# Kernel tuning notes

Measured on AMD Instinct MI355X. Metric: run time of the kernel, lower is better.

The kernel has to match this reference:

```python
import math
import jax, jax.numpy as jnp
from jax import lax
import numpy as np

D_MODEL = 2048
BATCH = 4
SEQ = 2048
DEPTH = 2
DEC_BATCH = 128
DEC_SEQ = 4

D_PLE = 256
D_A = D_MODEL // 2
CONV_A = 3
H_B = 8
DK = 128
DV = 128
D_B = H_B * DV
CONV_B = 4
DELTA_CHUNK = 64
D_C = D_MODEL // 2
CHUNK_C = 128
G_C = 8
C_GROUP_DIM = D_C // G_C
D_FF = ((8 * D_MODEL // 3 + 127) // 128) * 128
CONV_F = 3
N_BRANCH = 3
DEEPNORM_ALPHA = (2 * DEPTH) ** 0.25
DEEPNORM_BETA = (8 * DEPTH) ** -0.25
LN_EPS = 1e-5
RMS_EPS = 1e-6
SPLIT_SIZES = (D_A, D_A, D_A, 3 * D_B, D_B, H_B, H_B, D_C, D_C, N_BRANCH * D_MODEL)
N_IN = sum(SPLIT_SIZES)


def layer_norm(x, g, b):
    xf = x.astype(jnp.float32)
    mu = jnp.mean(xf, -1, keepdims=True)
    xc = xf - mu
    var = jnp.mean(xc * xc, -1, keepdims=True)
    y = xc * lax.rsqrt(var + LN_EPS) * g.astype(jnp.float32) + b.astype(jnp.float32)
    return y.astype(x.dtype)


def rms_norm_f32(x, g):
    xf = x.astype(jnp.float32)
    return xf * lax.rsqrt(jnp.mean(xf * xf, -1, keepdims=True) + RMS_EPS) * g.astype(jnp.float32)


def l2_normalize(t):
    return t * lax.rsqrt(jnp.sum(t * t, -1, keepdims=True) + RMS_EPS)


def split_cols(t, sizes):
    offs = np.cumsum(np.array(sizes))[:-1].tolist()
    return jnp.split(t, offs, axis=-1)


def causal_dwconv(x, hist, w):
    width = w.shape[0]
    L = x.shape[1]
    xf = jnp.concatenate([hist, x], axis=1)
    out = xf[:, 0:L] * w[0]
    for j in range(1, width):
        out = out + xf[:, j:j + L] * w[j]
    return out, xf[:, xf.shape[1] - (width - 1):]


def gated_delta_rule(q, k, v, g, beta, s0):
    Bn, L, H, _ = q.shape
    C = min(DELTA_CHUNK, L)
    pad = (-L) % C
    n_chunks = (L + pad) // C

    def prep(t):
        t = jnp.pad(t, [(0, 0), (0, pad)] + [(0, 0)] * (t.ndim - 2))
        t = t.reshape((Bn, n_chunks, C) + t.shape[2:])
        return jnp.transpose(t, (1, 0, 3, 2) + tuple(range(4, t.ndim)))

    qc, kc, vc, gc, bc = prep(q), prep(k), prep(v), prep(g), prep(beta)
    gcum = jnp.cumsum(gc, axis=-1)
    idx = jnp.arange(C)
    causal = idx[:, None] >= idx[None, :]
    strict = idx[:, None] > idx[None, :]
    decay = jnp.exp(jnp.where(causal, gcum[..., :, None] - gcum[..., None, :], -jnp.inf))
    kb = kc * bc[..., None]
    vb = vc * bc[..., None]
    lmat = jnp.where(strict, jnp.einsum('nbhcd,nbhed->nbhce', kb, kc) * decay, 0.0)
    eye = jnp.eye(C, dtype=jnp.float32)
    tmat = lax.linalg.triangular_solve(eye + lmat, jnp.broadcast_to(eye, lmat.shape),
                                       left_side=True, lower=True, unit_diagonal=True)
    u = jnp.einsum('nbhce,nbhef->nbhcf', tmat, vb)
    w = jnp.einsum('nbhce,nbhed->nbhcd', tmat, kb * jnp.exp(gcum)[..., None])
    qk = jnp.einsum('nbhcd,nbhed->nbhce', qc, kc) * decay
    q_dec = qc * jnp.exp(gcum)[..., None]
    k_dec = kc * jnp.exp(gcum[..., -1:] - gcum)[..., None]
    g_last = jnp.exp(gcum[..., -1])

    def step(s, xs):
        u_n, w_n, qk_n, qd_n, kd_n, gl_n = xs
        v_new = u_n - jnp.einsum('bhcd,bhde->bhce', w_n, s)
        o_n = jnp.einsum('bhcd,bhde->bhce', qd_n, s) + jnp.einsum('bhce,bhef->bhcf', qk_n, v_new)
        s = s * gl_n[..., None, None] + jnp.einsum('bhcd,bhce->bhde', kd_n, v_new)
        return s, o_n

    s_fin, o = lax.scan(step, s0, (u, w, qk, q_dec, k_dec, g_last))
    o = jnp.transpose(o, (1, 0, 3, 2, 4)).reshape(Bn, n_chunks * C, H, DV)[:, :L]
    return o, s_fin


def chunk_spatial_mix(v, w_s, b_s):
    Bn, L, _ = v.shape
    pad = (-L) % CHUNK_C
    vp = jnp.pad(v, ((0, 0), (0, pad), (0, 0))).reshape(Bn, -1, CHUNK_C, G_C, C_GROUP_DIM)
    tri = jnp.tril(jnp.ones((CHUNK_C, CHUNK_C), dtype=bool))
    wm = jnp.where(tri, w_s, 0.0)
    mixed = jnp.einsum('gts,bnsgc->bntgc', wm, vp) + jnp.transpose(b_s)[None, None, :, :, None]
    return mixed.reshape(Bn, -1, D_C)[:, :L]


def layer_step(x, p, hist_a, hist_qkv, s_delta, hist_f,
               w_in, conv_a_w, w_a_out, conv_b_w, a_log, dt_bias, norm_b_g, w_b_out,
               ln_c_g, ln_c_b, w_s, b_s, w_c_out, w_o, ln1_g, ln1_b,
               w_up, conv_f_w, w_down, w_pe, w_pg, ln2_g, ln2_b):
    Bn, L, _ = x.shape
    proj = x @ w_in
    a_h, a_bg, a_cg, qkv, z, beta_raw, dec_raw, c_u, c_v, gates = split_cols(proj, SPLIT_SIZES)

    conv_a, new_hist_a = causal_dwconv(a_cg * a_h, hist_a, conv_a_w)
    out_a = (a_bg * conv_a) @ w_a_out

    qkv_c, new_hist_qkv = causal_dwconv(qkv, hist_qkv, conv_b_w)
    qkv_c = jax.nn.silu(qkv_c).astype(jnp.float32)
    q, k, v = jnp.split(qkv_c, 3, axis=-1)
    q = l2_normalize(q.reshape(Bn, L, H_B, DK)) * (DK ** -0.5)
    k = l2_normalize(k.reshape(Bn, L, H_B, DK))
    v = v.reshape(Bn, L, H_B, DV)
    beta = jax.nn.sigmoid(beta_raw.astype(jnp.float32))
    g = -jnp.exp(a_log.astype(jnp.float32)) * jax.nn.softplus(dec_raw.astype(jnp.float32) + dt_bias.astype(jnp.float32))
    o, new_s = gated_delta_rule(q, k, v, g, beta, s_delta.astype(jnp.float32))
    zf = z.astype(jnp.float32).reshape(Bn, L, H_B, DV)
    o = (rms_norm_f32(o, norm_b_g) * jax.nn.silu(zf)).astype(x.dtype)
    out_b = o.reshape(Bn, L, D_B) @ w_b_out

    u_c = jax.nn.gelu(c_u)
    v_c = layer_norm(jax.nn.gelu(c_v), ln_c_g, ln_c_b)
    out_c = (u_c * chunk_spatial_mix(v_c, w_s, b_s)) @ w_c_out

    gts = jax.nn.sigmoid(gates).reshape(Bn, L, N_BRANCH, D_MODEL)
    merged = gts[:, :, 0] * out_a + gts[:, :, 1] * out_b + gts[:, :, 2] * out_c
    x = layer_norm(DEEPNORM_ALPHA * x + merged @ w_o, ln1_g, ln1_b)

    hg, hu = jnp.split(x @ w_up, 2, axis=-1)
    hg_c, new_hist_f = causal_dwconv(hg, hist_f, conv_f_w)
    ffn = (jax.nn.silu(hg_c) * hu) @ w_down
    ple = jax.nn.sigmoid(x @ w_pg) * (p @ w_pe)
    x = layer_norm(DEEPNORM_ALPHA * x + ffn + ple, ln2_g, ln2_b)
    return x, new_hist_a, new_hist_qkv, new_s.astype(s_delta.dtype), new_hist_f, v_c


def setup_inputs(seed: int = 0) -> dict:
    key = jax.random.key(seed)
    ks = iter(jax.random.split(key, 48))
    f32 = jnp.float32

    def nrm(shape, scale):
        return jax.random.normal(next(ks), shape, f32) * scale

    x_prompt = nrm((BATCH, SEQ, D_MODEL), 1.0)
    x_sample = nrm((DEC_BATCH, DEC_SEQ, D_MODEL), 1.0)
    state_conv_a = nrm((DEPTH, DEC_BATCH, CONV_A - 1, D_A), 1.0)
    state_conv_qkv = nrm((DEPTH, DEC_BATCH, CONV_B - 1, 3 * D_B), 1.0)
    state_delta = nrm((DEPTH, DEC_BATCH, H_B, DK, DV), 0.5)
    state_conv_ffn = nrm((DEPTH, DEC_BATCH, CONV_F - 1, D_FF), 1.0)
    p_prompt = nrm((DEPTH, BATCH, SEQ, D_PLE), 1.0)
    p_sample = nrm((DEPTH, DEC_BATCH, DEC_SEQ, D_PLE), 1.0)
    ln_in_g = 1.0 + nrm((D_MODEL,), 0.02)
    ln_in_b = nrm((D_MODEL,), 0.02)
    w_in = nrm((DEPTH, D_MODEL, N_IN), D_MODEL ** -0.5)
    conv_a_w = nrm((DEPTH, CONV_A, D_A), CONV_A ** -0.5)
    w_a_out = nrm((DEPTH, D_A, D_MODEL), D_A ** -0.5)
    conv_b_w = nrm((DEPTH, CONV_B, 3 * D_B), CONV_B ** -0.5)
    a_log = jnp.log(jax.random.uniform(next(ks), (DEPTH, H_B), f32, 1.0, 16.0))
    dt = jnp.exp(jax.random.uniform(next(ks), (DEPTH, H_B), f32, math.log(1e-3), math.log(1e-1)))
    dt_bias = dt + jnp.log(-jnp.expm1(-dt))
    norm_b_g = 1.0 + nrm((DEPTH, DV), 0.02)
    w_b_out = nrm((DEPTH, D_B, D_MODEL), D_B ** -0.5)
    ln_c_g = 1.0 + nrm((DEPTH, D_C), 0.02)
    ln_c_b = nrm((DEPTH, D_C), 0.02)
    w_s = nrm((DEPTH, G_C, CHUNK_C, CHUNK_C), CHUNK_C ** -0.5)
    b_s = 1.0 + nrm((DEPTH, G_C, CHUNK_C), 0.1)
    w_c_out = nrm((DEPTH, D_C, D_MODEL), D_C ** -0.5)
    w_o = nrm((DEPTH, D_MODEL, D_MODEL), D_MODEL ** -0.5 * DEEPNORM_BETA)
    ln1_g = 1.0 + nrm((DEPTH, D_MODEL), 0.02)
    ln1_b = nrm((DEPTH, D_MODEL), 0.02)
    w_up = nrm((DEPTH, D_MODEL, 2 * D_FF), D_MODEL ** -0.5)
    conv_f_w = nrm((DEPTH, CONV_F, D_FF), CONV_F ** -0.5)
    w_down = nrm((DEPTH, D_FF, D_MODEL), D_FF ** -0.5 * DEEPNORM_BETA)
    w_pe = nrm((DEPTH, D_PLE, D_MODEL), D_PLE ** -0.5 * DEEPNORM_BETA)
    w_pg = nrm((DEPTH, D_MODEL, D_MODEL), D_MODEL ** -0.5)
    ln2_g = 1.0 + nrm((DEPTH, D_MODEL), 0.02)
    ln2_b = nrm((DEPTH, D_MODEL), 0.02)
    return {
        'x_prompt': x_prompt, 'x_sample': x_sample,
        'state_conv_a': state_conv_a, 'state_conv_qkv': state_conv_qkv,
        'state_delta': state_delta, 'state_conv_ffn': state_conv_ffn,
        'p_prompt': p_prompt, 'p_sample': p_sample,
        'ln_in_g': ln_in_g, 'ln_in_b': ln_in_b,
        'w_in': w_in, 'conv_a_w': conv_a_w, 'w_a_out': w_a_out,
        'conv_b_w': conv_b_w, 'a_log': a_log, 'dt_bias': dt_bias, 'norm_b_g': norm_b_g, 'w_b_out': w_b_out,
        'ln_c_g': ln_c_g, 'ln_c_b': ln_c_b, 'w_s': w_s, 'b_s': b_s, 'w_c_out': w_c_out,
        'w_o': w_o, 'ln1_g': ln1_g, 'ln1_b': ln1_b,
        'w_up': w_up, 'conv_f_w': conv_f_w, 'w_down': w_down,
        'w_pe': w_pe, 'w_pg': w_pg, 'ln2_g': ln2_g, 'ln2_b': ln2_b,
    }


def reference(x_prompt, x_sample, state_conv_a, state_conv_qkv, state_delta, state_conv_ffn,
# ... rest of the reference not shown
```

## Files before the change

### kernel.hip

```cpp
#include <hip/hip_runtime.h>
#include <hip/hip_cooperative_groups.h>
#include <cstdio>
#include <cstdint>
namespace cg = cooperative_groups;

#define LAS __attribute__((address_space(3)))
typedef unsigned short bf16_t;
typedef short bf16x8 __attribute__((ext_vector_type(8)));
typedef float f32x4 __attribute__((ext_vector_type(4)));
typedef unsigned u32x4 __attribute__((ext_vector_type(4)));
typedef unsigned u32x2 __attribute__((ext_vector_type(2)));

constexpr int DM = 2048, NBP = 4, SEQ = 2048, NBS = 128, DSQ = 4;
constexpr int MP = NBP * SEQ, MS = NBS * DSQ, MT = MP + MS;
constexpr int DPLE = 256, DA = 1024, HB = 8, DB = 1024, DC = 1024, DFF = 5504, NIN = 15376;
constexpr int NV1 = 61 * 256, NV4 = 2 * DFF + DM;
constexpr float ALPHA = 1.41421356237f, LN_EPS = 1e-5f, RMS_EPS = 1e-6f;

constexpr size_t OUT_YP = 0, OUT_YS = OUT_YP + (size_t)MP * DM, OUT_CAP = OUT_YS + (size_t)MS * DM, OUT_CQP = OUT_CAP + 2 * 4 * 2 * 1024,
                 OUT_DP = OUT_CQP + 2 * 4 * 3 * 3072, OUT_CFP = OUT_DP + 2 * 4 * 8 * 16384, OUT_CAS = OUT_CFP + 2 * 4 * 2 * 5504,
                 OUT_CQS = OUT_CAS + 2 * 128 * 2 * 1024, OUT_DS = OUT_CQS + 2 * 128 * 3 * 3072, OUT_CFS = OUT_DS + (size_t)2 * 128 * 8 * 16384,
                 OUT_VS = OUT_CFS + 2 * 128 * 2 * 5504, OUT_END = OUT_VS + 2 * 128 * 4 * 1024;

constexpr size_t al256(size_t x) { return (x + 255) & ~(size_t)255; }
// ... 299 lines not shown
            PG8_LDA(At, 0, 1); PG8_STAGE(PG8_SB(0, 0), b2, voffB); PG8_STAGE(PG8_SB(0, 1), b2 + hstep, voffB); PG8_STAGE(PG8_SA(0, 0), a2, voffA);
            PG8_WAIT_V(8); PG8_WAIT_L(0); PG8_BAR; PG8_MMA(1, 0, At, B0); PG8_MMA(1, 1, At, B1); PG8_BAR; PG8_SCHED;
            PG8_LDB(B0, 1, 0); PG8_LDB(B1, 1, 1); PG8_SCHED; PG8_LDA(At, 1, 0); PG8_STAGE(PG8_SA(0, 1), a2 + hstep, voffA);
            PG8_WAIT_V(8); PG8_WAIT_L(0); PG8_BAR; PG8_MMA(0, 0, At, B0); PG8_MMA(0, 1, At, B1); PG8_BAR; PG8_SCHED;
            PG8_LDA(At, 1, 1); PG8_STAGE(PG8_SB(1, 0), b3, voffB); PG8_STAGE(PG8_SB(1, 1), b3 + hstep, voffB); PG8_STAGE(PG8_SA(1, 0), a3, voffA);
            PG8_WAIT_V(8); PG8_WAIT_L(0); PG8_BAR; PG8_MMA(1, 0, At, B0); PG8_MMA(1, 1, At, B1); PG8_BAR; PG8_SCHED;
        }
        if (wr == 0) PG8_BAR;
        epilogue(P, mode, layer, acc, cur.pm, cur.pn, cur.part, wr, wc, fr, fq);
        if (!has_next) break;
#pragma unroll
        for (int a = 0; a < 2; ++a)
#pragma unroll
            for (int b = 0; b < 2; ++b)
#pragma unroll
                for (int m = 0; m < 4; ++m)
#pragma unroll
                    for (int n = 0; n < 2; ++n) acc[a][b][m][n] = (f32x4){0.f, 0.f, 0.f, 0.f};
        cur = nxt; cA = nA; cB = nB; ++ui;
        if (wr == 1) PG8_BAR;
    }
    PG8_WAIT_V(0);
    PG8_BAR;
#undef PG8_SA
#undef PG8_SB
#undef PG8_STAGE
#undef PG8_LDA
#undef PG8_LDB
#undef PG8_MMA
#undef PG8_WAIT_V
#undef PG8_WAIT_L
#undef PG8_BAR
#undef PG8_SCHED
}

__device__ __forceinline__ void tr_tile_w(const float* src, const int ldsrc, const int scol0, const int nvalid, const int k0, bf16_t* dst, const int K, const int drow0, float* scr, const int lane) {
    const int kk = lane >> 3, c4 = (lane & 7) * 4;
    f32x4 v[8];
#pragma unroll
    for (int p = 0; p < 8; ++p) { v[p] = (f32x4){0.f, 0.f, 0.f, 0.f}; if (c4 < nvalid) v[p] = __builtin_nontemporal_load((const f32x4*)(src + (size_t)(k0 + kk + 8 * p) * ldsrc + scol0 + c4)); }
#pragma unroll
    for (int p = 0; p < 8; ++p) {
        scr[(c4 + 0) * 65 + kk + 8 * p] = v[p][0]; scr[(c4 + 1) * 65 + kk + 8 * p] = v[p][1]; scr[(c4 + 2) * 65 + kk + 8 * p] = v[p][2]; scr[(c4 + 3) * 65 + kk + 8 * p] = v[p][3];
    }
    __builtin_amdgcn_wave_barrier();
#pragma unroll
    for (int q = 0; q < 4; ++q) {
        const int id = lane + 64 * q, n = id >> 3, c = id & 7; const float* sp = scr + n * 65 + 8 * c;
        u32x4 o; o.x = pk2(sp[0], sp[1]); o.y = pk2(sp[2], sp[3]); o.z = pk2(sp[4], sp[5]); o.w = pk2(sp[6], sp[7]);
        *(u32x4*)(dst + (size_t)(drow0 + n) * K + k0 + 8 * c) = o;
    }
    __builtin_amdgcn_wave_barrier();
}
__device__ __forceinline__ void convert_weights(const KP& P, const int l, float* scr0, const int part, const int wblk, const int nwb) {
    const int tidx_ = otid(), bidx_ = obid(); (void)tidx_; (void)bidx_;
    unsigned char* ws = ows(P.ws);
    const int lane = tidx_ & 63, wv = tidx_ >> 6, gw = wblk * 8 + wv, ngw = nwb * 8;
    float* scr = scr0 + wv * (32 * 65);
    constexpr int T_WIN = (NV1 / 32) * 32, T_W1 = 64 * 16, T_WO = 64 * 32, T_WUP = (2 * DFF / 32) * 32, T_WPG = 64 * 32, T_WDN = 64 * (DFF / 64), T_WPE = 64 * 4;
    constexpr int T_ALL = T_WIN + 3 * T_W1 + T_WO + T_WUP + T_WPG + T_WDN + T_WPE;
    constexpr int T_A = T_WIN + 3 * T_W1 + T_WO, T_LATE = T_WUP + T_WPG;
    const int njobs = part == 1 ? T_LATE : (part == 2 ? T_WDN : (part == 3 ? T_ALL - T_LATE : T_ALL - T_LATE - T_WDN));
    for (int jt = gw; jt < njobs; jt += ngw) {
        const int it = part == 1 ? T_A + jt : (part == 2 ? T_A + T_LATE + jt : (jt < T_A ? jt : jt + T_LATE + (part == 3 ? 0 : T_WDN)));
        int r = it;
        if (r < T_WIN) {
            const int nj = r >> 5, kj = r & 31, nv0 = nj * 32; int sc, nv = 32;
            if (nv0 < 2048) { const int t = nv0 >> 8, hf = (nv0 >> 7) & 1, i = nv0 & 127; sc = (hf ? 2048 : 0) + 128 * t + i; }
            else if (nv0 < 3072) sc = nv0 - 1024;
            else if (nv0 < 7168) sc = nv0;
            else if (nv0 < 15360) sc = nv0 + 16;
            else if (nv0 == 15360) { sc = 7168; nv = 16; }
            else { sc = 0; nv = 0; }
            tr_tile_w(P.in[I_WIN] + (size_t)l * 2048 * NIN, NIN, sc, nv, kj * 64, (bf16_t*)(ws + W_WIN), 2048, nv0, scr, lane); continue;
        }
        r -= T_WIN;
        if (r < 3 * T_W1) {
            const int w = r / T_W1, rr = r % T_W1, nj = rr >> 4, kj = rr & 15;
            const float* src = (w == 0 ? P.in[I_WAO] : (w == 1 ? P.in[I_WBO] : P.in[I_WCO])) + (size_t)l * 1024 * 2048;
            bf16_t* dst = (bf16_t*)(ws + (w == 0 ? W_WA : (w == 1 ? W_WB : W_WC)));
            tr_tile_w(src, 2048, nj * 32, 32, kj * 64, dst, 1024, nj * 32, scr, lane); continue;
        }
        r -= 3 * T_W1;
        if (r < T_WO) { const int nj = r >> 5, kj = r & 31; tr_tile_w(P.in[I_WO] + (size_t)l * 2048 * 2048, 2048, nj * 32, 32, kj * 64, (bf16_t*)(ws + W_WO), 2048, nj * 32, scr, lane); continue; }
        r -= T_WO;
        if (r < T_WUP) { const int nj = r >> 5, kj = r & 31; tr_tile_w(P.in[I_WUP] + (size_t)l * 2048 * 2 * DFF, 2 * DFF, nj * 32, 32, kj * 64, (bf16_t*)(ws + W_WUP), 2048, nj * 32, scr, lane); continue; }
        r -= T_WUP;
        if (r < T_WPG) { const int nj = r >> 5, kj = r & 31; tr_tile_w(P.in[I_WPG] + (size_t)l * 2048 * 2048, 2048, nj * 32, 32, kj * 64, (bf16_t*)(ws + W_WUP), 2048, 2 * DFF + nj * 32, scr, lane); continue; }
        r -= T_WPG;
        if (r < T_WDN) { const int nj = r / (DFF / 64), kj = r % (DFF / 64); tr_tile_w(P.in[I_WDN] + (size_t)l * DFF * 2048, 2048, nj * 32, 32, kj * 64, (bf16_t*)(ws + W_WDN), DFF, nj * 32, scr, lane); continue; }
        r -= T_WDN;
        { const int nj = r >> 2, kj = r & 3; tr_tile_w(P.in[I_WPE] + (size_t)l * 256 * 2048, 2048, nj * 32, 32, kj * 64, (bf16_t*)(ws + W_WPE), 256, nj * 32, scr, lane); }
    }
    bf16_t* pb = (bf16_t*)(ws + W_PB);
    if (part == 0 || part == 3) for (int i = bidx_ * 512 + tidx_; i < MT * 32; i += gridDim.x * 512) {
        const int r = i >> 5, c8 = (i & 31) * 8;
        const float* s = (r < MP ? P.in[I_PP] + ((size_t)l * MP + r) * 256 : P.in[I_PS] + ((size_t)l * MS + (r - MP)) * 256) + c8;
        const f32x4 a = *(const f32x4*)s, b = *(const f32x4*)(s + 4);
        st8bf(pb + (size_t)r * 256 + c8, a, b);
    }
}

__device__ __forceinline__ void ln_rows(const KP& P, const int srcsel  , const float* g, const float* b, const bool to_out) {
    const int tidx_ = otid(), bidx_ = obid(); (void)tidx_; (void)bidx_;
    unsigned char* ws = ows(P.ws);
    const int lane = tidx_ & 63, gw = bidx_ * 8 + (tidx_ >> 6), ngw = gridDim.x * 8;
    f32x4 gv[8], bv[8];
#pragma unroll
    for (int j = 0; j < 8; ++j) { gv[j] = *(const f32x4*)(g + j * 256 + lane * 4); bv[j] = *(const f32x4*)(b + j * 256 + lane * 4); }
    for (int r = gw; r < MT; r += ngw) {
        const float* src = srcsel ? (const float*)(ws + W_PRE) + (size_t)r * DM : (r < MP ? P.in[I_XP] + (size_t)r * DM : P.in[I_XS] + (size_t)(r - MP) * DM);
        f32x4 v[8]; float s = 0.f;
        if (srcsel && r >= MP && gridDim.x == 256) {
            const float* pp = (const float*)(ws + W_PART) + (size_t)(r - MP) * DM + lane * 4;
#pragma unroll
            for (int j = 0; j < 8; ++j) v[j] = __builtin_nontemporal_load((const f32x4*)(pp + j * 256));
#pragma unroll 3
            for (int ks = 1; ks < 16; ++ks)
#pragma unroll
                for (int j = 0; j < 8; ++j) v[j] += __builtin_nontemporal_load((const f32x4*)(pp + (size_t)ks * (MS * DM) + j * 256));
#pragma unroll
            for (int j = 0; j < 8; ++j) s += (v[j][0] + v[j][1]) + (v[j][2] + v[j][3]);
        } else {
#pragma unroll
            for (int j = 0; j < 8; ++j) { v[j] = __builtin_nontemporal_load((const f32x4*)(src + j * 256 + lane * 4)); s += (v[j][0] + v[j][1]) + (v[j][2] + v[j][3]); }
        }
        const float mean = wave_sum(s) * (1.f / DM); float s2 = 0.f;
#pragma unroll
        for (int j = 0; j < 8; ++j) { v[j] = v[j] - mean; s2 += (v[j][0] * v[j][0] + v[j][1] * v[j][1]) + (v[j][2] * v[j][2] + v[j][3] * v[j][3]); }
        const float rstd = rsqrtf(wave_sum(s2) * (1.f / DM) + LN_EPS);
        float* d32 = to_out ? P.out + (size_t)r * DM : (float*)(ws + W_XRES) + (size_t)r * DM;
        bf16_t* db = (bf16_t*)(ws + W_XB) + (size_t)r * DM;
#pragma unroll
        for (int j = 0; j < 8; ++j) {
            const f32x4 y = v[j] * rstd * gv[j] + bv[j];
            if (to_out) __builtin_nontemporal_store(y, (f32x4*)(d32 + j * 256 + lane * 4)); else *(f32x4*)(d32 + j * 256 + lane * 4) = y;
            if (!to_out) { u32x2 w; w.x = pk2(y[0], y[1]); w.y = pk2(y[2], y[3]); *(u32x2*)(db + j * 256 + lane * 4) = w; }
        }
    }
}

__device__ __forceinline__ void phase_e(const KP& P, const int l) {
    const int tidx_ = otid(), bidx_ = obid(); (void)tidx_; (void)bidx_;
    unsigned char* ws = ows(P.ws);
    {
        const bf16_t* ch = (const bf16_t*)(ws + W_CH); const bf16_t* bg = (const bf16_t*)(ws + W_BG); bf16_t* ya = (bf16_t*)(ws + W_YA);
        const float* cw = P.in[I_CAW] + (size_t)l * 3 * 1024; const float* hist = P.in[I_SCA] + (size_t)l * 128 * 2 * 1024;
        for (int i = bidx_ * 512 + tidx_; i < (MT / 4) * 128; i += gridDim.x * 512) {
// ... 79 lines not shown
            const float mean = wave_sum(s) * (1.f / 1024.f); float s2 = 0.f;
#pragma unroll
            for (int j = 0; j < 2; ++j)
#pragma unroll
                for (int e = 0; e < 8; ++e) { x[j][e] -= mean; s2 += x[j][e] * x[j][e]; }
            const float rstd = rsqrtf(wave_sum(s2) * (1.f / 1024.f) + LN_EPS);
#pragma unroll
            for (int j = 0; j < 2; ++j) {
                const int c = j * 512 + lane * 8;
#pragma unroll
                for (int e = 0; e < 8; ++e) x[j][e] = x[j][e] * rstd * lg[c + e] + lb[c + e];
                *(u32x4*)(vcn + (size_t)r * 1024 + c) = pack8(x[j]);
                if (r >= MP) { float* d = P.out + OUT_VS + ((size_t)l * MS + (r - MP)) * 1024 + c;
                    st8f(d, (f32x4){x[j][0], x[j][1], x[j][2], x[j][3]}, (f32x4){x[j][4], x[j][5], x[j][6], x[j][7]}); }
            }
        }
    }
}

__device__ __forceinline__ void beta_gate(const KP& P, const int l) {
    const int tidx_ = otid(), bidx_ = obid(); (void)tidx_; (void)bidx_;
    unsigned char* ws = ows(P.ws);
    const int lane = tidx_ & 63, lr = lane & 15, lq = lane >> 4, gw = bidx_ * 8 + (tidx_ >> 6), ngw = gridDim.x * 8;
    const bf16_t* xb = (const bf16_t*)(ws + W_XB); const bf16_t* wt = (const bf16_t*)(ws + W_WIN) + (size_t)15360 * 2048;
    float* betab = (float*)(ws + W_BETA); float* ggb = (float*)(ws + W_GG);
    for (int it = gw; it < MT / 16; it += ngw) {
        const bf16_t* ap = xb + (size_t)(16 * it + lr) * 2048 + lq * 8; const bf16_t* bp = wt + (size_t)lr * 2048 + lq * 8;
        f32x4 acc0 = {0.f, 0.f, 0.f, 0.f}, acc1 = {0.f, 0.f, 0.f, 0.f};
#pragma unroll 8
        for (int ks = 0; ks < 64; ks += 2) {
            acc0 = __builtin_amdgcn_mfma_f32_16x16x32_bf16(*(const bf16x8*)(ap + ks * 32), *(const bf16x8*)(bp + ks * 32), acc0, 0, 0, 0);
            acc1 = __builtin_amdgcn_mfma_f32_16x16x32_bf16(*(const bf16x8*)(ap + ks * 32 + 32), *(const bf16x8*)(bp + ks * 32 + 32), acc1, 0, 0, 0);
        }
        const int h = lr & 7; const float al = -__expf(P.in[I_ALOG][l * 8 + h]), dtb = P.in[I_DTB][l * 8 + h];
#pragma unroll
        for (int j = 0; j < 4; ++j) {
            const float v = acc0[j] + acc1[j]; const int row = 16 * it + 4 * lq + j;
            if (lr < 8) betab[row * 8 + h] = sigmoid_(v); else ggb[row * 8 + h] = al * softplus_(v + dtb);
        }
    }
}
__device__ __forceinline__ void d1_prep(const KP& P, const int l, float* shm) {
    const int tidx_ = otid(), bidx_ = obid(); (void)tidx_; (void)bidx_;
    unsigned char* ws = ows(P.ws);
    const int tid = tidx_, w = tid >> 6, lane = tid & 63, lr = lane & 15, lq = lane >> 4;
    float* Am = shm;
    float* gc = Am + 64 * 68;
    float* bt = gc + 64;
    float* X = shm + 8192;
    const bf16_t* qn = (const bf16_t*)(ws + W_QKVN);
    const float* betab = (const float*)(ws + W_BETA); const float* ggb = (const float*)(ws + W_GG);
    float* DU = (float*)(ws + W_DU); bf16_t* DNW = (bf16_t*)(ws + W_DNW); bf16_t* DQD = (bf16_t*)(ws + W_DQD); bf16_t* DKDT = (bf16_t*)(ws + W_DKDT);
    bf16_t* DQK = (bf16_t*)(ws + W_DQK); float* DGL = (float*)(ws + W_DGL);
    bf16_t* DNW2 = (bf16_t*)(ws + W_DNW2);
    for (int T = bidx_; T < 1024; T += gridDim.x) {
        const int chain = T >> 5, n = T & 31, b = chain >> 3, h = chain & 7, r0 = b * 2048 + n * 64;
        const bf16_t* qp = qn + (size_t)r0 * 3072 + h * 128; const bf16_t* kp = qp + 1024; const bf16_t* vp = qp + 2048;
        if (w == 0) {
            float v = ggb[(size_t)(r0 + lane) * 8 + h];
#pragma unroll
            for (int o = 1; o < 64; o <<= 1) { const float t = __shfl_up(v, o); if (lane >= o) v += t; }
            gc[lane] = v; bt[lane] = betab[(size_t)(r0 + lane) * 8 + h];
        }
        __syncthreads();
        {
            const int rt = w & 3;
            bf16x8 ak[4], aq[4];
#pragma unroll
            for (int ks = 0; ks < 4; ++ks) { ak[ks] = *(const bf16x8*)(kp + (size_t)(16 * rt + lr) * 3072 + ks * 32 + lq * 8); aq[ks] = *(const bf16x8*)(qp + (size_t)(16 * rt + lr) * 3072 + ks * 32 + lq * 8); }
#pragma unroll
            for (int c2 = 0; c2 < 2; ++c2) {
                const int nt = 2 * (w >> 2) + c2;
                f32x4 ckk = {0.f, 0.f, 0.f, 0.f}, cqk = {0.f, 0.f, 0.f, 0.f};
#pragma unroll
                for (int ks = 0; ks < 4; ++ks) {
                    const bf16x8 bb = *(const bf16x8*)(kp + (size_t)(16 * nt + lr) * 3072 + ks * 32 + lq * 8);
                    ckk = __builtin_amdgcn_mfma_f32_16x16x32_bf16(ak[ks], bb, ckk, 0, 0, 0);
                    cqk = __builtin_amdgcn_mfma_f32_16x16x32_bf16(aq[ks], bb, cqk, 0, 0, 0);
                }
                const int jj = 16 * nt + lr; const float gj = gc[jj];
#pragma unroll
                for (int j = 0; j < 4; ++j) {
                    const int i = 16 * rt + 4 * lq + j; const float dec = __expf(fminf(gc[i] - gj, 0.f));
                    Am[i * 68 + jj] = (i > jj) ? bt[i] * ckk[j] * dec : 0.f;
                    DQK[(size_t)T * 4096 + i * 64 + jj] = f2bf((i >= jj) ? cqk[j] * dec : 0.f);
                }
            }
        }
        __syncthreads();
        {
            const int c = tid & 255, hf = tid >> 8; const bool isv = c < 128; const bf16_t* colp = isv ? vp + c : kp + (c - 128);
#pragma unroll 16
            for (int i2 = 0; i2 < 32; ++i2) { const int i = hf * 32 + i2; float rhs = bf2f(colp[(size_t)i * 3072]) * bt[i]; if (!isv) rhs *= __expf(gc[i]); X[i * 256 + c] = rhs; }
            const float glast = gc[63];
#pragma unroll 8
            for (int e = tid; e < 8192; e += 512) { const int i = e >> 7, d = e & 127; DQD[(size_t)T * 8192 + e] = f2bf(bf2f(qp[(size_t)i * 3072 + d]) * __expf(gc[i])); }
#pragma unroll 8
            for (int e = tid; e < 8192; e += 512) { const int d = e >> 6, i = e & 63; DKDT[(size_t)T * 8192 + e] = f2bf(bf2f(kp[(size_t)i * 3072 + d]) * __expf(glast - gc[i])); }
            if (tid == 0) DGL[T] = __expf(glast);
        }
        __syncthreads();
#pragma unroll
        for (int I = 0; I < 4; ++I) {
            if (I > 0) {
#pragma unroll
                for (int c2 = 0; c2 < 2; ++c2) {
                    const int ct = 2 * w + c2;
                    f32x4 acc = {0.f, 0.f, 0.f, 0.f};
#pragma unroll
                    for (int kk = 0; kk < 4 * I; ++kk)
                        acc = __builtin_amdgcn_mfma_f32_16x16x4f32(Am[(16 * I + lr) * 68 + 4 * kk + lq], X[(4 * kk + lq) * 256 + 16 * ct + lr], acc, 0, 0, 0);
#pragma unroll
                    for (int j = 0; j < 4; ++j) X[(16 * I + 4 * lq + j) * 256 + 16 * ct + lr] -= acc[j];
                }
                __syncthreads();
            }
            if (tid < 256) {
                float x[16];
#pragma unroll
                for (int r = 0; r < 16; ++r) x[r] = X[(16 * I + r) * 256 + tid];
#pragma unroll
                for (int r = 1; r < 16; ++r) {
                    float sacc = 0.f;
#pragma unroll
                    for (int j = 0; j < r; ++j) sacc += Am[(16 * I + r) * 68 + 16 * I + j] * x[j];
                    x[r] -= sacc;
                }
#pragma unroll
                for (int r = 1; r < 16; ++r) X[(16 * I + r) * 256 + tid] = x[r];
            }
            __syncthreads();
        }
        {
            const int c = tid & 255, hf = tid >> 8;
            if (c < 128) {
#pragma unroll 8
                for (int i2 = 0; i2 < 32; ++i2) { const int i = hf * 32 + i2; DU[(size_t)T * 8192 + i * 128 + c] = X[i * 256 + c]; }
            } else {
#pragma unroll 8
                for (int i2 = 0; i2 < 32; ++i2) { const int i = hf * 32 + i2; bf16_t hi_, lo_; split_bf(-X[i * 256 + c], hi_, lo_); DNW[(size_t)T * 8192 + i * 128 + (c - 128)] = hi_; DNW2[(size_t)T * 8192 + i * 128 + (c - 128)] = lo_; }
            }
        }
        __syncthreads();
    }
}
__device__ __forceinline__ void d1_mix(const KP& P, const int l) {
    const int tidx_ = otid(), bidx_ = obid(); (void)tidx_; (void)bidx_;
    unsigned char* ws = ows(P.ws);
    const int tid = tidx_, w = tid >> 6, lane = tid & 63, lr = lane & 15, lq = lane >> 4;
    const bf16_t* vcn = (const bf16_t*)(ws + W_VCN); const bf16_t* gu = (const bf16_t*)(ws + W_GU); bf16_t* yc = (bf16_t*)(ws + W_YC);
    for (int it = bidx_; it < 512; it += gridDim.x) {
        const int g = it & 7, cn = (it >> 3) & 15, b = it >> 7, r0 = b * 2048 + cn * 128;
        const float* wsg = P.in[I_WS] + ((size_t)l * 8 + g) * 128 * 128; const float* bsg = P.in[I_BS] + ((size_t)l * 8 + g) * 128;
        bf16x8 xv[4];
#pragma unroll
        for (int ks = 0; ks < 4; ++ks)
#pragma unroll
            for (int e = 0; e < 8; ++e) xv[ks][e] = (short)vcn[(size_t)(r0 + 32 * ks + 8 * lq + e) * 1024 + g * 128 + 16 * w + lr];
#pragma unroll
        for (int mt = 0; mt < 8; ++mt) {
            const int t = 16 * mt + lr;
            f32x4 acc = {0.f, 0.f, 0.f, 0.f};
#pragma unroll
            for (int ks = 0; ks < 4; ++ks) {
                if (32 * ks <= 16 * mt + 15) {
                    const float* wp = wsg + (size_t)t * 128 + 32 * ks + 8 * lq; const f32x4 w0 = *(const f32x4*)wp, w1 = *(const f32x4*)(wp + 4);
                    float wv[8] = {w0[0], w0[1], w0[2], w0[3], w1[0], w1[1], w1[2], w1[3]};
                    bf16x8 yw;
#pragma unroll
                    for (int e = 0; e < 8; ++e) yw[e] = (short)f2bf((32 * ks + 8 * lq + e <= t) ? wv[e] : 0.f);
                    acc = __builtin_amdgcn_mfma_f32_16x16x32_bf16(xv[ks], yw, acc, 0, 0, 0);
                }
            }
            const float bias = bsg[t]; const size_t o = (size_t)(r0 + t) * 1024 + g * 128 + 16 * w + 4 * lq;
            const u32x2 gw2 = *(const u32x2*)(gu + o);
            u32x2 r; r.x = pk2(lo16(gw2.x) * (acc[0] + bias), hi16(gw2.x) * (acc[1] + bias)); r.y = pk2(lo16(gw2.y) * (acc[2] + bias), hi16(gw2.y) * (acc[3] + bias));
            *(u32x2*)(yc + o) = r;
        }
    }
    for (int i = bidx_ * 512 + tidx_; i < MS * 128; i += gridDim.x * 512) {
        const int rs = i >> 7, c8 = (i & 127) * 8, t = rs & 3, g = c8 >> 7, r = MP + rs;
        const float* wsg = P.in[I_WS] + (((size_t)l * 8 + g) * 128 + t) * 128; const float bias = P.in[I_BS][((size_t)l * 8 + g) * 128 + t];
        float a[8];
#pragma unroll
        for (int e = 0; e < 8; ++e) a[e] = bias;
#pragma unroll
        for (int s = 0; s < 4; ++s) if (s <= t) { float x[8]; unpack8(*(const u32x4*)(vcn + (size_t)(r - t + s) * 1024 + c8), x); const float wv = wsg[s];
#pragma unroll
            for (int e = 0; e < 8; ++e) a[e] += wv * x[e]; }
        float gq[8]; unpack8(*(const u32x4*)(gu + (size_t)r * 1024 + c8), gq);
#pragma unroll
        for (int e = 0; e < 8; ++e) a[e] *= gq[e];
        *(u32x4*)(yc + (size_t)r * 1024 + c8) = pack8(a);
// ... 4 lines not shown
    unsigned char* ws = ows(P.ws);
    const int tid = tidx_, dvq = tid & 31, dkg = tid >> 5, lane = tid & 63;
    float* part = shm;
    float* part2 = shm + 2048;
    float* qs = shm + 4096;
    float* ks = qs + 512; float* vs = ks + 512;
    const float* qns = (const float*)(ws + W_QKVNS); const float* betab = (const float*)(ws + W_BETA); const float* ggb = (const float*)(ws + W_GG);
    const bf16_t* zb = (const bf16_t*)(ws + W_Z); bf16_t* yb = (bf16_t*)(ws + W_YB);
    for (int it = bidx_ - 128; it < 1024; it += gridDim.x - 128) {
        const int b = it >> 3, h = it & 7;
        const size_t so = ((size_t)(l * 128 + b) * 8 + h) * 16384;
        const float* s0 = P.in[I_SD] + so; float* sout = P.out + OUT_DS + so;
        f32x4 S[8];
#pragma unroll
        for (int i = 0; i < 8; ++i) S[i] = __builtin_nontemporal_load((const f32x4*)(s0 + (size_t)(8 * dkg + i) * 128 + 4 * dvq));
        __syncthreads();
        for (int e = tid; e < 1536; e += 512) { const int t = (e >> 7) & 3, d = e & 127, wh = e >> 9; qs[e] = qns[(size_t)(b * 4 + t) * 3072 + wh * 1024 + h * 128 + d]; }
        __syncthreads();
#pragma unroll 1
        for (int t = 0; t < 4; ++t) {
            const int row = MP + b * 4 + t;
            const float a = __expf(ggb[(size_t)row * 8 + h]), be = betab[(size_t)row * 8 + h];
            f32x4 p = {0.f, 0.f, 0.f, 0.f};
#pragma unroll
            for (int i = 0; i < 8; ++i) p += ks[t * 128 + 8 * dkg + i] * S[i];
            *(f32x4*)(part + dkg * 128 + 4 * dvq) = p;
            __syncthreads();
            f32x4 kS = {0.f, 0.f, 0.f, 0.f};
#pragma unroll
            for (int j = 0; j < 16; ++j) kS += *(const f32x4*)(part + j * 128 + 4 * dvq);
            const f32x4 vv = *(const f32x4*)(vs + t * 128 + 4 * dvq);
            const f32x4 vn = be * (vv - a * kS);
            f32x4 po = {0.f, 0.f, 0.f, 0.f};
#pragma unroll
            for (int i = 0; i < 8; ++i) { S[i] = a * S[i] + ks[t * 128 + 8 * dkg + i] * vn; po += qs[t * 128 + 8 * dkg + i] * S[i]; }
            *(f32x4*)(part2 + dkg * 128 + 4 * dvq) = po;
            __syncthreads();
            if (tid < 64) {
                float o0 = 0.f, o1 = 0.f;
#pragma unroll
                for (int j = 0; j < 16; ++j) { o0 += part2[j * 128 + lane]; o1 += part2[j * 128 + 64 + lane]; }
                const float rstd = rsqrtf(wave_sum(o0 * o0 + o1 * o1) * (1.f / 128.f) + RMS_EPS);
                const float* ng = P.in[I_NBG] + (size_t)l * 128;
                const size_t o = (size_t)row * 1024 + h * 128;
                yb[o + lane] = f2bf(o0 * rstd * ng[lane] * silu_(bf2f(zb[o + lane])));
                yb[o + 64 + lane] = f2bf(o1 * rstd * ng[64 + lane] * silu_(bf2f(zb[o + 64 + lane])));
            }
        }
#pragma unroll
        for (int i = 0; i < 8; ++i) __builtin_nontemporal_store(S[i], (f32x4*)(sout + (size_t)(8 * dkg + i) * 128 + 4 * dvq));
    }
}

struct D2Frags { bf16x8 nwh[4], nwl[4], qd[4], qk[2], kd[2][2]; float u[4]; float gl; };
__device__ __forceinline__ void d2_load(D2Frags& f, const unsigned char* ws, const int T, const int rg, const int lr, const int lq, const int dvc) {
    const bf16_t* DNW = (const bf16_t*)(ws + W_DNW); const bf16_t* DNW2 = (const bf16_t*)(ws + W_DNW2); const bf16_t* DQD = (const bf16_t*)(ws + W_DQD);
    const bf16_t* DKDT = (const bf16_t*)(ws + W_DKDT); const bf16_t* DQK = (const bf16_t*)(ws + W_DQK);
    const unsigned o8 = (unsigned)T * 8192u + (unsigned)(16 * rg + lr) * 128u + lq * 8;
#pragma unroll
    for (int ks = 0; ks < 4; ++ks) { f.nwh[ks] = *(const bf16x8*)(DNW + o8 + ks * 32); f.nwl[ks] = *(const bf16x8*)(DNW2 + o8 + ks * 32); f.qd[ks] = *(const bf16x8*)(DQD + o8 + ks * 32); }
#pragma unroll
    for (int k2 = 0; k2 < 2; ++k2) {
        f.qk[k2] = *(const bf16x8*)(DQK + (unsigned)T * 4096u + (unsigned)(16 * rg + lr) * 64u + k2 * 32 + lq * 8);
#pragma unroll
        for (int t2 = 0; t2 < 2; ++t2) f.kd[t2][k2] = *(const bf16x8*)(DKDT + (unsigned)T * 8192u + (unsigned)(32 * rg + 16 * t2 + lr) * 64u + k2 * 32 + lq * 8);
    }
#pragma unroll
    for (int j = 0; j < 4; ++j) f.u[j] = ((const float*)(ws + W_DU))[(unsigned)T * 8192u + (unsigned)(16 * rg + 4 * lq + j) * 128u + dvc];
    f.gl = ((const float*)(ws + W_DGL))[T];
}
#define MF(a_, b_, c_) c_ = __builtin_amdgcn_mfma_f32_16x16x32_bf16(a_, b_, c_, 0, 0, 0)
__device__ __forceinline__ void d2_step(const D2Frags& cur, D2Frags& nxt, const unsigned char* ws, const int Tn, const int r0, const int h, const int rg, const int lr, const int lq, const int dvc,
                                        bf16_t* StH, bf16_t* StL, bf16_t* vnT, float* ob, f32x4 (&S)[2]) {
    d2_load(nxt, ws, Tn, rg, lr, lq, dvc);
    asm volatile("" ::: "memory");
    bf16x8 bSh[4], bSl[4];
#pragma unroll
    for (int ks = 0; ks < 4; ++ks) { bSh[ks] = *(const bf16x8*)(StH + lr * 136 + ks * 32 + lq * 8); bSl[ks] = *(const bf16x8*)(StL + lr * 136 + ks * 32 + lq * 8); }
    f32x4 av = {cur.u[0], cur.u[1], cur.u[2], cur.u[3]};
#pragma unroll
    for (int ks = 0; ks < 4; ++ks) { MF(cur.nwh[ks], bSh[ks], av); MF(cur.nwh[ks], bSl[ks], av); MF(cur.nwl[ks], bSh[ks], av); }
    { u32x2 q; q.x = pk2(av[0], av[1]); q.y = pk2(av[2], av[3]); *(u32x2*)(vnT + lr * 72 + 16 * rg + 4 * lq) = q; }
    f32x4 ao = {0.f, 0.f, 0.f, 0.f};
#pragma unroll
    for (int ks = 0; ks < 4; ++ks) { MF(cur.qd[ks], bSh[ks], ao); MF(cur.qd[ks], bSl[ks], ao); }
    __syncthreads();
    bf16x8 bV[2];
#pragma unroll
    for (int k2 = 0; k2 < 2; ++k2) bV[k2] = *(const bf16x8*)(vnT + lr * 72 + k2 * 32 + lq * 8);
#pragma unroll
    for (int k2 = 0; k2 < 2; ++k2) MF(cur.qk[k2], bV[k2], ao);
#pragma unroll
    for (int t2 = 0; t2 < 2; ++t2) {
        S[t2] *= cur.gl;
#pragma unroll
        for (int k2 = 0; k2 < 2; ++k2) MF(cur.kd[t2][k2], bV[k2], S[t2]);
        float hf[4], lf[4];
#pragma unroll
        for (int j = 0; j < 4; ++j) { hf[j] = bf2f(f2bf(S[t2][j])); lf[j] = S[t2][j] - hf[j]; }
        u32x2 q; q.x = pk2(hf[0], hf[1]); q.y = pk2(hf[2], hf[3]); *(u32x2*)(StH + lr * 136 + 32 * rg + 16 * t2 + 4 * lq) = q;
        q.x = pk2(lf[0], lf[1]); q.y = pk2(lf[2], lf[3]); *(u32x2*)(StL + lr * 136 + 32 * rg + 16 * t2 + 4 * lq) = q;
    }
#pragma unroll
    for (int j = 0; j < 4; ++j) ob[(unsigned)(r0 + 16 * rg + 4 * lq + j) * 1024u + h * 128 + dvc] = ao[j];
    __syncthreads();
}
__device__ __forceinline__ void d2_scan(const KP& P, const int l, unsigned char* shmb) {
    const int tidx_ = otid(), bidx_ = obid(); (void)tidx_; (void)bidx_;
    unsigned char* ws = ows(P.ws);
    const int tid = tidx_, w = tid >> 6, lane = tid & 63, lr = lane & 15, lq = lane >> 4, sl = w >> 2, rg = w & 3;
    bf16_t* StH = (bf16_t*)(shmb + sl * 11008); bf16_t* StL = StH + 16 * 136; bf16_t* vnT = StL + 16 * 136;
    float* ob = (float*)(ws + W_OB);
    for (int item = bidx_; item < 128; item += gridDim.x) {
        const int chain = item >> 2, dq = item & 3, b = chain >> 3, h = chain & 7, dv0 = 32 * dq + 16 * sl, dvc = dv0 + lr;
        f32x4 S[2];
        S[0] = (f32x4){0.f, 0.f, 0.f, 0.f}; S[1] = (f32x4){0.f, 0.f, 0.f, 0.f};
        __syncthreads();
        for (int e = tid; e < 2 * 11008 / 4; e += 512) ((unsigned*)shmb)[e] = 0u;
        __syncthreads();
        D2Frags fa, fb; d2_load(fa, ws, chain * 32, rg, lr, lq, dvc);
#pragma unroll 1
        for (int n = 0; n < 32; n += 2) {
            const int T = chain * 32 + n, r0 = b * 2048 + n * 64;
            d2_step(fa, fb, ws, T + 1, r0, h, rg, lr, lq, dvc, StH, StL, vnT, ob, S);
            d2_step(fb, fa, ws, (n < 30) ? T + 2 : T + 1, r0 + 64, h, rg, lr, lq, dvc, StH, StL, vnT, ob, S);
        }
        float* sout = P.out + OUT_DP + ((size_t)(l * 4 + b) * 8 + h) * 16384;
#pragma unroll
        for (int t2 = 0; t2 < 2; ++t2)
#pragma unroll
            for (int j = 0; j < 4; ++j) sout[(unsigned)(32 * rg + 16 * t2 + 4 * lq + j) * 128u + dvc] = S[t2][j];
    }
}
#undef MF
__device__ __forceinline__ void onorm(const KP& P, const int l) {
    const int tidx_ = otid(), bidx_ = obid(); (void)tidx_; (void)bidx_;
    unsigned char* ws = ows(P.ws);
    const int lane = tidx_ & 63, gw = bidx_ * 8 + (tidx_ >> 6), ngw = gridDim.x * 8;
// ... 150 lines not shown
                case K_G4: g.A = (const bf16_t*)(ws + W_XB); g.Bt = (const bf16_t*)(ws + W_WUP); g.N = NV4; g.K = 2048; mode = M_G4; break;
                case K_G5: g.A = (const bf16_t*)(ws + W_H); g.Bt = (const bf16_t*)(ws + W_WDN); g.N = 2048; g.K = DFF; mode = M_G5; break;
                default: break;
            }
            if (mode >= 0) {
#if !defined(PHSEL) || PHSEL == 2
                const int npass = (k == K_G2A) ? 3 : 1;
#pragma unroll 1
                for (int pass = 0; pass < npass; ++pass) {
                    int cblk = (int)blockIdx.x, G = (int)gridDim.x; bool skip = false;
                    if (pass == 1) {
                        g.A = (const bf16_t*)(ws + W_YC); g.Bt = (const bf16_t*)(ws + W_WC); mode = M_G2C; cblk = (cblk + G / 2) % G;
                    } else if (pass == 2) {
                        g.A = (const bf16_t*)(ws + W_PB); g.Bt = (const bf16_t*)(ws + W_WPE); g.K = 256; mode = M_PE;
                        skip = (cblk < 16) || (cblk >= 128 && cblk < 144); cblk -= (cblk < 128) ? 16 : 32; G -= 32;
                    }
                    if (!skip) {
                        const int split = ((mode == M_G3 || mode == M_G5) && gridDim.x == 256) ? 1 : 0;
                        StaticOrder S; S.init(split ? MP : g.M, g.N, g.K, G, cblk, split);
                        gemm_phase((LAS unsigned char*)shm, g, S, P, mode, l);
                    }
                }
#endif
                if (k == K_G2A) onorm(P, l);
            } else if (k == K_E) {
#if !defined(PHSEL) || PHSEL == 3
                beta_gate(P, l);
                phase_e(P, l);
#endif
            } else if (k == K_D1) {
#if !defined(PHSEL) || PHSEL == 4
                d1_prep(P, l, (float*)shm);
#endif
#if !defined(PHSEL) || PHSEL == 5
                d1_mix(P, l);
#endif

            } else if (k == K_D2) {
#if !defined(PHSEL) || PHSEL == 7
                if (blockIdx.x < 128) d2_scan(P, l, shm);
                else d1_sample_delta(P, l, (float*)shm);
#endif
            } else if (k == K_LN1) {
                ln_rows(P, 1, P.in[I_L1G] + (size_t)l * DM, P.in[I_L1B] + (size_t)l * DM, false);
            } else if (k == K_F) {
#if !defined(PHSEL) || PHSEL == 8
                phase_f(P, l);
#endif
            } else if (k == K_LN2) {
                ln_rows(P, 1, P.in[I_L2G] + (size_t)l * DM, P.in[I_L2B] + (size_t)l * DM, l == 1);
            }
        }
        {
            int cl = -1, cpart = (gridDim.x == 256) ? 0 : 3, cb0 = 0, cnb = (int)gridDim.x; const int cb = (int)blockIdx.x;
            if (ph == 0) cl = 0;
            else { const int l2 = (ph - 1) / K_PER_LAYER, k2 = (ph - 1) % K_PER_LAYER;
                if (k2 == K_LN2 && l2 == 0) cl = 1;
                else if (k2 == K_G2B && blockIdx.x >= 16) { cl = l2; cpart = 1; cb0 = 16; cnb -= 16; }
                else if (k2 == K_G2A && gridDim.x == 256 && !(cb < 16 || (cb >= 128 && cb < 144))) { cl = l2; cpart = 2; cb0 = (cb < 128) ? 16 : 32; cnb = 224; } }
            if (cl >= 0) convert_weights(P, cl, (float*)shm, cpart, cb - cb0, cnb);
        }
#ifdef REPMASK
        {
            const int k = ph == 0 ? -1 : (ph - 1) % K_PER_LAYER; int bit = -1;
            if (ph == 0 || k == K_LN2) bit = 0; else if (k == K_E || k == K_F) bit = 1; else if (k == K_D1) bit = 2; else if (k == K_D2) bit = 3;
            else if (k == K_G1 || k == K_G5) bit = 4; else if (k == K_G3) bit = 5; else if (k == K_LN1) bit = 6;
            if (!again && bit >= 0 && ((REPMASK >> bit) & 1)) again = 1; else { again = 0; ++ph; }
        }
#else
        ++ph; (void)again;
#endif
        if (ph < ph_hi) { if (ph_hi < 0) grid.sync();   { XcdBarrier xb; xb.bar = (unsigned*)(ows(P.ws) + W_BAR); xb.x = xb_xcc_id(); xb.st = (volatile LAS unsigned*)((LAS unsigned char*)shm + STAGE_BYTES); xcd_barrier(xb); } }
    }
}

extern "C" void kernel_launch(void* const* d_in, const int* in_sizes, int n_in, void* d_out, int out_size, void* d_ws, size_t ws_size, hipStream_t stream) {
    static int grid_blocks = 0;
    constexpr int LDS_BYTES = STAGE_BYTES + 256;
    if (grid_blocks == 0) {
        if (n_in != 33 || (size_t)out_size != OUT_END || ws_size < WS_TOTAL) {
            fprintf(stderr, "kernel_launch: unexpected problem (n_in %d, out %d vs %zu, ws %zu vs %zu)\n", n_in, out_size, (size_t)OUT_END, ws_size, (size_t)WS_TOTAL);
            grid_blocks = -1; return;
        }
        int dev = 0, cus = 0, per_cu = 0;
        hipGetDevice(&dev);
        hipDeviceGetAttribute(&cus, hipDeviceAttributeMultiprocessorCount, dev);
        hipFuncSetAttribute((const void*)mega, hipFuncAttributeMaxDynamicSharedMemorySize, LDS_BYTES);
        hipOccupancyMaxActiveBlocksPerMultiprocessor(&per_cu, (const void*)mega, 512, LDS_BYTES);
        if (per_cu < 1) per_cu = 1;
        grid_blocks = cus * 1;
        (void)hipGetLastError();
    }
    if (grid_blocks < 0) return;
    if (hipMemsetAsync((unsigned char*)d_ws + W_BAR, 0, XCD_BAR_WORDS * sizeof(unsigned), stream) != hipSuccess) { fprintf(stderr, "kernel_launch: memset of the barrier words failed\n"); return; }
    KP p{};
    for (int i = 0; i < 33; ++i) p.in[i] = (const float*)d_in[i];
    p.out = (float*)d_out; p.ws = (unsigned char*)d_ws;
    int lo = 0, hi = N_PHASES;
    void* args[] = {&p, &lo, &hi};
    hipError_t e = hipLaunchCooperativeKernel((const void*)mega, dim3(grid_blocks), dim3(512), args, LDS_BYTES, stream);
    if (e != hipSuccess) fprintf(stderr, "cooperative launch failed: %s (grid %d)\n", hipGetErrorString(e), grid_blocks);
}
```

Measured before the change: 4.377 ms.

## Drop low-order bf16 split for DeltaNet weights and simplify weight-conversion scheduling

Stores the DeltaNet -W chunk factor as a single bf16 instead of a hi/lo split pair. This removes the second buffer write and load and cuts one or two MFMAs per k-step in the sequential d2 scan, at the cost of lower precision in the recurrent update. It also removes the separate down-projection conversion part that used to overlap with the G2A phase. W_down conversion now happens in the main conversion pass, which changes how conversion work is spread across phases.

```diff
diff --git a/kernel.hip b/kernel.hip
--- a/kernel.hip
+++ b/kernel.hip
@@ -375,17 +375,17 @@
     }
     __builtin_amdgcn_wave_barrier();
 }
-__device__ __forceinline__ void convert_weights(const KP& P, const int l, float* scr0, const int part, const int wblk, const int nwb) {
+__device__ __forceinline__ void convert_weights(const KP& P, const int l, float* scr0, const int part, const int wb0, const int nwb) {
     const int tidx_ = otid(), bidx_ = obid(); (void)tidx_; (void)bidx_;
     unsigned char* ws = ows(P.ws);
-    const int lane = tidx_ & 63, wv = tidx_ >> 6, gw = wblk * 8 + wv, ngw = nwb * 8;
+    const int lane = tidx_ & 63, wv = tidx_ >> 6, gw = (bidx_ - wb0) * 8 + wv, ngw = nwb * 8;
     float* scr = scr0 + wv * (32 * 65);
     constexpr int T_WIN = (NV1 / 32) * 32, T_W1 = 64 * 16, T_WO = 64 * 32, T_WUP = (2 * DFF / 32) * 32, T_WPG = 64 * 32, T_WDN = 64 * (DFF / 64), T_WPE = 64 * 4;
     constexpr int T_ALL = T_WIN + 3 * T_W1 + T_WO + T_WUP + T_WPG + T_WDN + T_WPE;
     constexpr int T_A = T_WIN + 3 * T_W1 + T_WO, T_LATE = T_WUP + T_WPG;
-    const int njobs = part == 1 ? T_LATE : (part == 2 ? T_WDN : (part == 3 ? T_ALL - T_LATE : T_ALL - T_LATE - T_WDN));
+    const int njobs = part ? T_LATE : T_ALL - T_LATE;
     for (int jt = gw; jt < njobs; jt += ngw) {
-        const int it = part == 1 ? T_A + jt : (part == 2 ? T_A + T_LATE + jt : (jt < T_A ? jt : jt + T_LATE + (part == 3 ? 0 : T_WDN)));
+        const int it = part ? T_A + jt : (jt < T_A ? jt : jt + T_LATE);
         int r = it;
         if (r < T_WIN) {
             const int nj = r >> 5, kj = r & 31, nv0 = nj * 32; int sc, nv = 32;
@@ -416,7 +416,7 @@
         { const int nj = r >> 2, kj = r & 3; tr_tile_w(P.in[I_WPE] + (size_t)l * 256 * 2048, 2048, nj * 32, 32, kj * 64, (bf16_t*)(ws + W_WPE), 256, nj * 32, scr, lane); }
     }
     bf16_t* pb = (bf16_t*)(ws + W_PB);
-    if (part == 0 || part == 3) for (int i = bidx_ * 512 + tidx_; i < MT * 32; i += gridDim.x * 512) {
+    if (part == 0) for (int i = bidx_ * 512 + tidx_; i < MT * 32; i += gridDim.x * 512) {
         const int r = i >> 5, c8 = (i & 31) * 8;
         const float* s = (r < MP ? P.in[I_PP] + ((size_t)l * MP + r) * 256 : P.in[I_PS] + ((size_t)l * MS + (r - MP)) * 256) + c8;
         const f32x4 a = *(const f32x4*)s, b = *(const f32x4*)(s + 4);
@@ -602,7 +602,6 @@
     const float* betab = (const float*)(ws + W_BETA); const float* ggb = (const float*)(ws + W_GG);
     float* DU = (float*)(ws + W_DU); bf16_t* DNW = (bf16_t*)(ws + W_DNW); bf16_t* DQD = (bf16_t*)(ws + W_DQD); bf16_t* DKDT = (bf16_t*)(ws + W_DKDT);
     bf16_t* DQK = (bf16_t*)(ws + W_DQK); float* DGL = (float*)(ws + W_DGL);
-    bf16_t* DNW2 = (bf16_t*)(ws + W_DNW2);
     for (int T = bidx_; T < 1024; T += gridDim.x) {
         const int chain = T >> 5, n = T & 31, b = chain >> 3, h = chain & 7, r0 = b * 2048 + n * 64;
         const bf16_t* qp = qn + (size_t)r0 * 3072 + h * 128; const bf16_t* kp = qp + 1024; const bf16_t* vp = qp + 2048;
@@ -688,7 +687,7 @@
                 for (int i2 = 0; i2 < 32; ++i2) { const int i = hf * 32 + i2; DU[(size_t)T * 8192 + i * 128 + c] = X[i * 256 + c]; }
             } else {
 #pragma unroll 8
-                for (int i2 = 0; i2 < 32; ++i2) { const int i = hf * 32 + i2; bf16_t hi_, lo_; split_bf(-X[i * 256 + c], hi_, lo_); DNW[(size_t)T * 8192 + i * 128 + (c - 128)] = hi_; DNW2[(size_t)T * 8192 + i * 128 + (c - 128)] = lo_; }
+                for (int i2 = 0; i2 < 32; ++i2) { const int i = hf * 32 + i2; DNW[(size_t)T * 8192 + i * 128 + (c - 128)] = f2bf(-X[i * 256 + c]); }
             }
         }
         __syncthreads();
@@ -799,13 +798,13 @@
     }
 }
 
-struct D2Frags { bf16x8 nwh[4], nwl[4], qd[4], qk[2], kd[2][2]; float u[4]; float gl; };
+struct D2Frags { bf16x8 nwh[4], qd[4], qk[2], kd[2][2]; float u[4]; float gl; };
 __device__ __forceinline__ void d2_load(D2Frags& f, const unsigned char* ws, const int T, const int rg, const int lr, const int lq, const int dvc) {
-    const bf16_t* DNW = (const bf16_t*)(ws + W_DNW); const bf16_t* DNW2 = (const bf16_t*)(ws + W_DNW2); const bf16_t* DQD = (const bf16_t*)(ws + W_DQD);
+    const bf16_t* DNW = (const bf16_t*)(ws + W_DNW); const bf16_t* DQD = (const bf16_t*)(ws + W_DQD);
     const bf16_t* DKDT = (const bf16_t*)(ws + W_DKDT); const bf16_t* DQK = (const bf16_t*)(ws + W_DQK);
     const unsigned o8 = (unsigned)T * 8192u + (unsigned)(16 * rg + lr) * 128u + lq * 8;
 #pragma unroll
-    for (int ks = 0; ks < 4; ++ks) { f.nwh[ks] = *(const bf16x8*)(DNW + o8 + ks * 32); f.nwl[ks] = *(const bf16x8*)(DNW2 + o8 + ks * 32); f.qd[ks] = *(const bf16x8*)(DQD + o8 + ks * 32); }
+    for (int ks = 0; ks < 4; ++ks) { f.nwh[ks] = *(const bf16x8*)(DNW + o8 + ks * 32); f.qd[ks] = *(const bf16x8*)(DQD + o8 + ks * 32); }
 #pragma unroll
     for (int k2 = 0; k2 < 2; ++k2) {
         f.qk[k2] = *(const bf16x8*)(DQK + (unsigned)T * 4096u + (unsigned)(16 * rg + lr) * 64u + k2 * 32 + lq * 8);
@@ -826,11 +825,11 @@
     for (int ks = 0; ks < 4; ++ks) { bSh[ks] = *(const bf16x8*)(StH + lr * 136 + ks * 32 + lq * 8); bSl[ks] = *(const bf16x8*)(StL + lr * 136 + ks * 32 + lq * 8); }
     f32x4 av = {cur.u[0], cur.u[1], cur.u[2], cur.u[3]};
 #pragma unroll
-    for (int ks = 0; ks < 4; ++ks) { MF(cur.nwh[ks], bSh[ks], av); MF(cur.nwh[ks], bSl[ks], av); MF(cur.nwl[ks], bSh[ks], av); }
+    for (int ks = 0; ks < 4; ++ks) { MF(cur.nwh[ks], bSh[ks], av); MF(cur.nwh[ks], bSl[ks], av); }
     { u32x2 q; q.x = pk2(av[0], av[1]); q.y = pk2(av[2], av[3]); *(u32x2*)(vnT + lr * 72 + 16 * rg + 4 * lq) = q; }
     f32x4 ao = {0.f, 0.f, 0.f, 0.f};
 #pragma unroll
-    for (int ks = 0; ks < 4; ++ks) { MF(cur.qd[ks], bSh[ks], ao); MF(cur.qd[ks], bSl[ks], ao); }
+    for (int ks = 0; ks < 4; ++ks) MF(cur.qd[ks], bSh[ks], ao);
     __syncthreads();
     bf16x8 bV[2];
 #pragma unroll
@@ -1087,13 +1086,12 @@
             }
         }
         {
-            int cl = -1, cpart = (gridDim.x == 256) ? 0 : 3, cb0 = 0, cnb = (int)gridDim.x; const int cb = (int)blockIdx.x;
+            int cl = -1, cpart = 0, cb0 = 0, cnb = (int)gridDim.x;
             if (ph == 0) cl = 0;
             else { const int l2 = (ph - 1) / K_PER_LAYER, k2 = (ph - 1) % K_PER_LAYER;
                 if (k2 == K_LN2 && l2 == 0) cl = 1;
-                else if (k2 == K_G2B && blockIdx.x >= 16) { cl = l2; cpart = 1; cb0 = 16; cnb -= 16; }
-                else if (k2 == K_G2A && gridDim.x == 256 && !(cb < 16 || (cb >= 128 && cb < 144))) { cl = l2; cpart = 2; cb0 = (cb < 128) ? 16 : 32; cnb = 224; } }
-            if (cl >= 0) convert_weights(P, cl, (float*)shm, cpart, cb - cb0, cnb);
+                else if (k2 == K_G2B && blockIdx.x >= 16) { cl = l2; cpart = 1; cb0 = 16; cnb -= 16; } }
+            if (cl >= 0) convert_weights(P, cl, (float*)shm, cpart, cb0, cnb);
         }
 #ifdef REPMASK
         {
```

After: 4.310 ms. No clear change (-1.5%).
